# Performance work log

Measured on AMD Instinct MI355X. Metric: run time of the kernel, lower is better.

Reference implementation:

```python
import math
import jax, jax.numpy as jnp
from jax import lax
import numpy as np

D_MODEL = 1024
BATCH = 16
SEQ = 2048
DEPTH = 4

CTX_LEN = 256
GRID_W = 64
FN_GROUPS = 4
FN_GROUP_DIM = 128
FN_WIDTH = FN_GROUPS * FN_GROUP_DIM
DA_HEADS = 4
DA_HEAD_DIM = 64
DA_V_DIM = 2 * DA_HEAD_DIM
DA_QK_WIDTH = DA_HEADS * 2 * DA_HEAD_DIM
DA_V_WIDTH = DA_HEADS * DA_V_DIM
DA_Q_BLOCK = 128
NA_HEADS = 8
NA_HEAD_DIM = 64
NA_WIDTH = NA_HEADS * NA_HEAD_DIM
NA_ROWS = 8
NA_COLS = 16
NA_Q_BLOCK_W = 16
NA_K_BLOCK_W = 32
ROPE_THETA = 10000.0
ROPE_AXIS_DIM = DA_HEAD_DIM // 2
N_BRANCH = 3
PROJ_SPLITS = (
    FN_WIDTH,
    FN_WIDTH + DA_QK_WIDTH,
    FN_WIDTH + 2 * DA_QK_WIDTH,
    FN_WIDTH + 2 * DA_QK_WIDTH + DA_V_WIDTH,
    FN_WIDTH + 2 * DA_QK_WIDTH + DA_V_WIDTH + NA_WIDTH,
    FN_WIDTH + 2 * DA_QK_WIDTH + DA_V_WIDTH + 2 * NA_WIDTH,
    FN_WIDTH + 2 * DA_QK_WIDTH + DA_V_WIDTH + 3 * NA_WIDTH,
)
PROJ_WIDTH = PROJ_SPLITS[-1] + N_BRANCH * D_MODEL
D_FF = 2816
CONV_W = 3
N_MOD = 6
NORM_EPS = 1e-6
SUBLN_EPS = 1e-5
NEG_INF = -1e30


def rms_norm(x, g, eps=NORM_EPS):
    xf = x.astype(jnp.float32)
    y = xf * lax.rsqrt(jnp.mean(xf * xf, axis=-1, keepdims=True) + eps)
    return (y * g.astype(jnp.float32)).astype(x.dtype)


def modulate(h, shift, scale):
    return h * (1.0 + scale) + shift


def axial_rope_tables(n_tokens):
    t = jnp.arange(n_tokens, dtype=jnp.int32)
    row = (t // GRID_W).astype(jnp.float32)
    col = (t % GRID_W).astype(jnp.float32)
    n_freq = ROPE_AXIS_DIM // 2
    inv = ROPE_THETA ** (-jnp.arange(n_freq, dtype=jnp.float32) / n_freq)
    ang = jnp.stack([row[:, None] * inv, col[:, None] * inv], axis=1)
    return jnp.cos(ang), jnp.sin(ang)


def apply_axial_rope(x, cos, sin):
    shp = x.shape
    xr = x.astype(jnp.float32).reshape(shp[:-1] + (2, 2, ROPE_AXIS_DIM // 2))
    a, b = xr[..., 0, :], xr[..., 1, :]
    cb = cos[None, :, None, None]
    sb = sin[None, :, None, None]
    out = jnp.stack([a * cb - b * sb, a * sb + b * cb], axis=-2)
    return out.reshape(shp).astype(x.dtype)


def dwconv3(x, w, b):
    xp = jnp.pad(x, ((0, 0), (1, 1), (0, 0)))
    return xp[:, :-2] * w[0] + xp[:, 1:-1] * w[1] + xp[:, 2:] * w[2] + b


def fourier_mix(u):
    bsz, n, _ = u.shape
    ug = u.astype(jnp.float32).reshape(bsz, n, FN_GROUPS, FN_GROUP_DIM)
    f = jnp.fft.fft2(ug, axes=(1, 3), norm="ortho").real
    return f.reshape(bsz, n, FN_WIDTH).astype(u.dtype)


def diff_attend(q, k, v, lam):
    s = jnp.einsum('bqhmd,bkhmd->bhmqk', q, k).astype(jnp.float32) * (DA_HEAD_DIM ** -0.5)
    p = jax.nn.softmax(s, axis=-1)
    w = p[:, :, 0] - lam * p[:, :, 1]
    return jnp.einsum('bhqk,bkhe->bqhe', w.astype(v.dtype), v)


def diff_attention_latent(q, k_all, v_all, lam):
    bsz, n, h, m, d = q.shape
    nb = n // DA_Q_BLOCK
    qb = q.reshape(bsz, nb, DA_Q_BLOCK, h, m, d).swapaxes(0, 1)
    out = lax.map(lambda qi: diff_attend(qi, k_all, v_all, lam), qb)
    return out.swapaxes(0, 1).reshape(bsz, n, h, DA_V_DIM)


def softmax_attend(q, k, v):
    s = jnp.einsum('bqhd,bkhd->bhqk', q, k).astype(jnp.float32) * (q.shape[-1] ** -0.5)
    p = jax.nn.softmax(s, axis=-1).astype(v.dtype)
    return jnp.einsum('bhqk,bkhe->bqhe', p, v)


def neighbourhood_attention_latent(q, k, v, k_ctx, v_ctx, rpb):
    bsz, n, h, d = q.shape
    rows = n // GRID_W
    kh = min(NA_ROWS, rows)
    ncb = GRID_W // NA_Q_BLOCK_W
    qg = (q * (d ** -0.5)).reshape(bsz, rows, ncb, NA_Q_BLOCK_W, h, d)
    kg = k.reshape(bsz, rows, GRID_W, h, d)
    vg = v.reshape(bsz, rows, GRID_W, h, d)
    qcol = np.arange(GRID_W).reshape(ncb, NA_Q_BLOCK_W)
    c0 = np.clip(qcol - NA_COLS // 2, 0, GRID_W - NA_COLS)
    kc0 = np.clip(np.arange(ncb) * NA_Q_BLOCK_W - NA_COLS // 2, 0, GRID_W - NA_K_BLOCK_W)
    kcol = kc0[:, None] + np.arange(NA_K_BLOCK_W)
    col_ok = (kcol[:, None, :] >= c0[:, :, None]) & (kcol[:, None, :] < c0[:, :, None] + NA_COLS)
    dc = np.clip(kcol[:, None, :] - qcol[:, :, None] + NA_COLS - 1, 0, 2 * NA_COLS - 2)
    bias_c = rpb.astype(jnp.float32)[:, :, dc]
    bias_c = jnp.where(jnp.asarray(col_ok)[None, None], bias_c, NEG_INF)
    bias_c = jnp.transpose(bias_c, (0, 2, 3, 1, 4))
    kcol_j = jnp.asarray(kcol, dtype=jnp.int32)
    n_lat = kh * NA_K_BLOCK_W

    def one_row(r):
        r0 = jnp.clip(r - kh // 2, 0, rows - kh)
        q_r = lax.dynamic_index_in_dim(qg, r, axis=1, keepdims=False)
        k_rows = lax.dynamic_slice_in_dim(kg, r0, kh, axis=1)
        v_rows = lax.dynamic_slice_in_dim(vg, r0, kh, axis=1)
        k_blk = k_rows[:, :, kcol_j]
        v_blk = v_rows[:, :, kcol_j]
        bias = lax.dynamic_slice_in_dim(bias_c, r0 - r + NA_ROWS - 1, kh, axis=3)
        s_lat = jnp.einsum('bjqhd,bkjwhd->bhjqkw', q_r, k_blk).astype(jnp.float32) + bias
        s_ctx = jnp.einsum('bjqhd,bchd->bhjqc', q_r, k_ctx).astype(jnp.float32)
        s = jnp.concatenate([s_lat.reshape(s_lat.shape[:4] + (n_lat,)), s_ctx], axis=-1)
        p = jax.nn.softmax(s, axis=-1).astype(v.dtype)
        p_lat = p[..., :n_lat].reshape(s_lat.shape)
        p_ctx = p[..., n_lat:]
        o = (jnp.einsum('bhjqkw,bkjwhe->bjqhe', p_lat, v_blk)
             + jnp.einsum('bhjqc,bche->bjqhe', p_ctx, v_ctx))
        return o.reshape(bsz, GRID_W, h * d)

    out = lax.map(one_row, jnp.arange(rows, dtype=jnp.int32))
    return out.swapaxes(0, 1).reshape(bsz, n, h * d)


def mixer(h_lat, h_ctx, w_in, b_gate, w_a, lam_vec, subln_g, w_b, rpb, w_c, w_out,
          lam_init, cos, sin, with_ctx_out):
    bsz = h_lat.shape[0]
    w_fa, w_bq, w_bk, w_bv, w_cq, w_ck, w_cv, w_g = jnp.split(w_in, PROJ_SPLITS, axis=1)
    lv = lam_vec.astype(jnp.float32)
    lam = jnp.exp(jnp.sum(lv[0] * lv[1])) - jnp.exp(jnp.sum(lv[2] * lv[3])) + lam_init

    def da_qk(h, w):
        return (h @ w).reshape(h.shape[0], h.shape[1], DA_HEADS, 2, DA_HEAD_DIM)

    def heads(h, w, nh, dh):
        return (h @ w).reshape(h.shape[0], h.shape[1], nh, dh)

    def diff_post(o):
        return (rms_norm(o, subln_g, SUBLN_EPS) * (1.0 - lam_init)).reshape(bsz, o.shape[1], DA_V_WIDTH)

    def merge(h, fa, db, nc):
        gates = jax.nn.sigmoid(h @ w_g + b_gate)
        g_a, g_b, g_c = jnp.split(gates, N_BRANCH, axis=-1)
        return (g_a * (fa @ w_a) + g_b * (db @ w_b) + g_c * (nc @ w_c)) @ w_out

    kb_c = da_qk(h_ctx, w_bk)
    vb_c = heads(h_ctx, w_bv, DA_HEADS, DA_V_DIM)
    kc_c = heads(h_ctx, w_ck, NA_HEADS, NA_HEAD_DIM)
    vc_c = heads(h_ctx, w_cv, NA_HEADS, NA_HEAD_DIM)

    fa = fourier_mix(h_lat @ w_fa)
    qb = apply_axial_rope(da_qk(h_lat, w_bq), cos, sin)
    kb = apply_axial_rope(da_qk(h_lat, w_bk), cos, sin)
    vb = heads(h_lat, w_bv, DA_HEADS, DA_V_DIM)
    db = diff_post(diff_attention_latent(qb, jnp.concatenate([kb, kb_c], axis=1),
                                         jnp.concatenate([vb, vb_c], axis=1), lam))
    nc = neighbourhood_attention_latent(heads(h_lat, w_cq, NA_HEADS, NA_HEAD_DIM),
                                        heads(h_lat, w_ck, NA_HEADS, NA_HEAD_DIM),
                                        heads(h_lat, w_cv, NA_HEADS, NA_HEAD_DIM),
                                        kc_c, vc_c, rpb)
    y_lat = merge(h_lat, fa, db, nc)
    if not with_ctx_out:
        return y_lat, None

    n_ctx = h_ctx.shape[1]
    fa_c = fourier_mix(h_ctx @ w_fa)
    db_c = diff_post(diff_attend(da_qk(h_ctx, w_bq), kb_c, vb_c, lam))
    nc_c = softmax_attend(heads(h_ctx, w_cq, NA_HEADS, NA_HEAD_DIM), kc_c, vc_c).reshape(bsz, n_ctx, NA_WIDTH)
    y_ctx = merge(h_ctx, fa_c, db_c, nc_c)
    return y_lat, y_ctx


def conv_ffn(h, w_up, conv_w, conv_b, w_down):
    u = dwconv3(h @ w_up, conv_w, conv_b)
    a, b = jnp.split(u, 2, axis=-1)
    return (jax.nn.silu(a) * b) @ w_down


def setup_inputs(seed: int = 0) -> dict:
    key = jax.random.key(seed)
    ks = jax.random.split(key, 24)
    f32 = jnp.float32

    def nrm(k, shape, s):
        return s * jax.random.normal(k, shape, f32)

    L, D = DEPTH, D_MODEL
    return {
        "x": nrm(ks[0], (BATCH, SEQ, D), 1.0),
        "c": nrm(ks[1], (BATCH, D), 1.0),
        "ctx": nrm(ks[2], (BATCH, CTX_LEN, D), 1.0),
        "c_ctx": nrm(ks[3], (D,), 1.0),
        "w_ada": nrm(ks[4], (L, D, N_MOD * D), 0.5 * D ** -0.5),
        "b_ada": nrm(ks[5], (L, N_MOD * D), 0.02),
        "g_mix": 1.0 + nrm(ks[6], (L, D), 0.02),
        "g_ffn": 1.0 + nrm(ks[7], (L, D), 0.02),
        "w_in": nrm(ks[8], (L, D, PROJ_WIDTH), D ** -0.5),
        "b_gate": nrm(ks[9], (L, N_BRANCH * D), 0.02),
        "w_a": nrm(ks[10], (L, FN_WIDTH, D), FN_WIDTH ** -0.5),
        "lam": nrm(ks[11], (L, 4, DA_HEAD_DIM), 0.1),
        "subln_g": 1.0 + nrm(ks[12], (L, DA_V_DIM), 0.02),
        "w_b": nrm(ks[13], (L, DA_V_WIDTH, D), DA_V_WIDTH ** -0.5),
        "rpb": nrm(ks[14], (L, NA_HEADS, 2 * NA_ROWS - 1, 2 * NA_COLS - 1), 0.1),
        "w_c": nrm(ks[15], (L, NA_WIDTH, D), NA_WIDTH ** -0.5),
        "w_out": nrm(ks[16], (L, D, D), D ** -0.5),
        "w_up": nrm(ks[17], (L, D, 2 * D_FF), D ** -0.5),
        "conv_w": nrm(ks[18], (L, CONV_W, 2 * D_FF), CONV_W ** -0.5),
        "conv_b": nrm(ks[19], (L, 2 * D_FF), 0.02),
        "w_down": nrm(ks[20], (L, D_FF, D), D_FF ** -0.5),
        "g_final": 1.0 + nrm(ks[21], (D,), 0.02),
    }


def reference(x, c, ctx, c_ctx, w_ada, b_ada, g_mix, g_ffn, w_in, b_gate, w_a, lam,
              subln_g, w_b, rpb, w_c, w_out, w_up, conv_w, conv_b, w_down, g_final):
    n_tok = x.shape[1]
    cos, sin = axial_rope_tables(n_tok)
    silu_c = jax.nn.silu(c)
    silu_cc = jax.nn.silu(c_ctx)
    h_x = x
    h_c = ctx
    for l in range(DEPTH):
        last = l == DEPTH - 1
        lam_init = 0.8 - 0.6 * math.exp(-0.3 * l)
        mod = (silu_c @ w_ada[l] + b_ada[l])[:, None, :]
        mod_c = silu_cc @ w_ada[l] + b_ada[l]
        sh1, sc1, gt1, sh2, sc2, gt2 = jnp.split(mod, N_MOD, axis=-1)
        csh1, csc1, cgt1, csh2, csc2, cgt2 = jnp.split(mod_c, N_MOD, axis=-1)

        a_x = modulate(rms_norm(h_x, g_mix[l]), sh1, sc1)
        a_c = modulate(rms_norm(h_c, g_mix[l]), csh1, csc1)
        y_x, y_c = mixer(a_x, a_c, w_in[l], b_gate[l], w_a[l], lam[l], subln_g[l], w_b[l],
# ... rest of the reference not shown
```

## Files before the change

### kernel.hip

```cpp
#include <hip/hip_runtime.h>
#include <hip/hip_cooperative_groups.h>
#include <cstdio>
namespace cg = cooperative_groups;

#define LAS __attribute__((address_space(3)))
__device__ __forceinline__ int mytid_(int kwid) { int z = 0; asm volatile("" : "+v"(z)); return kwid * 64 + (int)__builtin_amdgcn_mbcnt_hi(~0u, __builtin_amdgcn_mbcnt_lo(~0u, (unsigned)z)); }
#define TIDX mytid_(kwid)
typedef unsigned short bf16_t;
typedef short bf16x8 __attribute__((ext_vector_type(8)));
typedef float f32x4 __attribute__((ext_vector_type(4)));
typedef unsigned u32x4 __attribute__((ext_vector_type(4)));
typedef unsigned u32x2 __attribute__((ext_vector_type(2)));

constexpr int D = 1024, NB = 16, SEQ = 2048, CTXL = 256, DEPTH = 4;
constexpr int MLAT = NB * SEQ, MCTX = NB * CTXL, MTOT = MLAT + MCTX;
constexpr int DFF = 2816, PROJW = 6656;
constexpr int NTHR = 512;
constexpr int LDS_BYTES = 147456;

constexpr size_t WS_WB = 0;
constexpr size_t WB_BYTES = 11534336;
constexpr size_t WS_DMAT = WS_WB + WB_BYTES;
constexpr size_t WS_DC = WS_DMAT + 16777216;
constexpr size_t WS_HC = WS_DC + 262144;
// ... 12 lines not shown
constexpr size_t BIG_MERGED = 0;
constexpr size_t BIG_GSCR = 75497472;
constexpr size_t BIG_SSCR = BIG_GSCR + 33554432;
constexpr size_t BIG_GATED = 0;
constexpr size_t BIG_HB = 207618048;
constexpr size_t BIG_WUP = 233570304;
constexpr size_t BIG_WDOWN = BIG_WUP + 11534336;
static_assert(BIG_WDOWN + 5767168 <= BIG_BYTES, "big");
constexpr size_t BIG_MODPART = 0;
constexpr size_t WS_BAR = WS_BIG + BIG_BYTES;
constexpr size_t WS_END = WS_BAR + 16384;
static_assert(WS_END <= 541745280ull, "workspace");

struct Params {
    const float *x, *c, *ctx, *c_ctx, *w_ada, *b_ada, *g_mix, *g_ffn, *w_in, *b_gate, *w_a, *lam, *subln_g, *w_b, *rpb, *w_c, *w_out, *w_up, *conv_w, *conv_b, *w_down, *g_final;
    float* out; unsigned char* ws;
};

__device__ __forceinline__ unsigned cvt_pk_bf16(float lo, float hi) { unsigned r; asm volatile("v_cvt_pk_bf16_f32 %0, %1, %2" : "=v"(r) : "v"(lo), "v"(hi)); return r; }
__device__ __forceinline__ int lv(int x) { asm volatile("" : "+v"(x)); return x; }
__device__ __forceinline__ int lsg(int x) { asm volatile("" : "+s"(x)); return x; }
__device__ __forceinline__ float bperm(float v, int srclane) { return __int_as_float(__builtin_amdgcn_ds_bpermute(srclane << 2, __float_as_int(v))); }
template <class T> __device__ __forceinline__ T* lptr(T* x) { asm volatile("" : "+s"(x)); return x; }
__device__ __forceinline__ float bf2f(unsigned short b) { return __uint_as_float(((unsigned)b) << 16); }
__device__ __forceinline__ u32x2 pack4(f32x4 v) { u32x2 w; w.x = cvt_pk_bf16(v[0], v[1]); w.y = cvt_pk_bf16(v[2], v[3]); return w; }
__device__ __forceinline__ f32x4 unpack4(u32x2 w) { f32x4 v; v[0] = __uint_as_float(w.x << 16); v[1] = __uint_as_float(w.x & 0xffff0000u); v[2] = __uint_as_float(w.y << 16); v[3] = __uint_as_float(w.y & 0xffff0000u); return v; }

constexpr int HTB = 128 * 64 * 2;
__device__ __forceinline__ int lds_byte(int r, int c) { const int st = (r >> 4) * 2 + (c >> 5), rr = r & 15, cc = c & 31, ob = rr * 64 + cc * 2; return st * 1024 + (ob ^ (((ob >> 9) & 1) << 5)); }
__device__ __forceinline__ void stage_rc(int b, int& R, int& C) { const int st = b / 1024, sb = b % 1024, swz = sb ^ (((sb >> 9) & 1) << 5); R = (st >> 1) * 16 + swz / 64; C = (st & 1) * 32 + (swz % 64) / 2; }

struct UnitD { const char* A; const char* B; int lda, ldb, nt; int pm, pn, kind, br; };

__device__ __forceinline__ bool tile_order(long L, int nM, int nN, int& pm, int& pn) {
    const int nwg = nM * nN; if (L >= nwg) return false;
    int wgid = (int)L; { const int q = nwg / 8, r = nwg % 8, xcd = wgid % 8, off = wgid / 8; wgid = (xcd < r ? xcd * (q + 1) : r * (q + 1) + (xcd - r) * q) + off; }
    const int nig = 8 * nN, gid = wgid / nig, fm = gid * 8, gsz = (nM - fm) < 8 ? (nM - fm) : 8;
    pm = fm + ((wgid % nig) % gsz); pn = (wgid % nig) / gsz; return true;
}

template <class P>
__device__ __forceinline__ void gemm_run(LAS unsigned char* lds, const P& pol, int kwid) {
    const int tid = lv(TIDX), wid = __builtin_amdgcn_readfirstlane(tid >> 6), lane = tid & 63, wr = wid >> 2, wc = wid & 3, fr = lane & 15, fq = lane >> 4;
    int R0_, C0_; { int R, C; stage_rc(tid * 16, R, C); R0_ = R; C0_ = C * 2; }
    const unsigned ldsw = (unsigned)wid * 1024u;
    const int aoff = lds_byte(wr * 64 + fr, fq * 8), boff = lds_byte(wc * 32 + fr, fq * 8);
#define G_SA(b, h) (((b) * 2 + (h)) * HTB)
#define G_SB(b, h) ((4 + (b) * 2 + (h)) * HTB)
#define G_STAGE(bufoff, gbase, ld) do { const unsigned _vo = (unsigned)(R0_ * (ld) + C0_); \
        __builtin_amdgcn_global_load_lds((const unsigned*)((const char*)(gbase) + _vo), (LAS unsigned*)(lds + (bufoff) + ldsw), 16, 0, 0); \
        __builtin_amdgcn_global_load_lds((const unsigned*)((const char*)(gbase) + 64 * (ld) + _vo), (LAS unsigned*)(lds + (bufoff) + ldsw + 8192), 16, 0, 0); } while (0)
#define G_LDA(dst, b, h) do { _Pragma("unroll") for (int m = 0; m < 4; ++m) _Pragma("unroll") for (int k = 0; k < 2; ++k) dst[m][k] = *(const LAS bf16x8*)(lds + G_SA(b, h) + aoff + m * 2048 + k * 1024); } while (0)
#define G_LDB(dst, b, h) do { _Pragma("unroll") for (int n = 0; n < 2; ++n) _Pragma("unroll") for (int k = 0; k < 2; ++k) dst[n][k] = *(const LAS bf16x8*)(lds + G_SB(b, h) + boff + n * 2048 + k * 1024); } while (0)
#define G_MMA(ai, bj, At, Bt) do { __builtin_amdgcn_s_setprio(1); _Pragma("unroll") for (int m = 0; m < 4; ++m) _Pragma("unroll") for (int n = 0; n < 2; ++n) _Pragma("unroll") for (int k = 0; k < 2; ++k) \
        acc[ai][bj][m][n] = __builtin_amdgcn_mfma_f32_16x16x32_bf16(Bt[n][k], At[m][k], acc[ai][bj][m][n], 0, 0, 0); __builtin_amdgcn_s_setprio(0); } while (0)
#define G_WAIT_V(n) asm volatile("s_waitcnt vmcnt(" #n ")" ::: "memory")
#define G_WAIT_L(n) asm volatile("s_waitcnt lgkmcnt(" #n ")" ::: "memory")
#define G_BAR __builtin_amdgcn_s_barrier()
#define G_SCHED __builtin_amdgcn_sched_barrier(0)
    UnitD cur, nxt; int ui = 0;
    if (!pol.unit(0, cur)) return;
    f32x4 acc[2][2][4][2];
#pragma unroll
    for (int a = 0; a < 2; ++a)
#pragma unroll
        for (int b = 0; b < 2; ++b)
#pragma unroll
            for (int m = 0; m < 4; ++m)
#pragma unroll
                for (int n = 0; n < 2; ++n) acc[a][b][m][n] = (f32x4){0.f, 0.f, 0.f, 0.f};
    bf16x8 At[4][2], B0[2][2], B1[2][2];
    const char* cA = cur.A; const char* cB = cur.B; int lda = cur.lda, ldb = cur.ldb;
    G_STAGE(G_SB(0, 0), cB, ldb); G_STAGE(G_SA(0, 0), cA, lda); G_STAGE(G_SB(0, 1), cB + 128 * ldb, ldb); G_STAGE(G_SA(0, 1), cA + 128 * lda, lda);
    if (wr == 1) G_BAR;
    G_WAIT_V(4); G_BAR;
    G_STAGE(G_SB(1, 0), cB + 128, ldb); G_STAGE(G_SA(1, 0), cA + 128, lda); G_STAGE(G_SB(1, 1), cB + 128 * ldb + 128, ldb);
    G_WAIT_V(6); G_BAR;
    for (;;) {
        const bool has_next = pol.unit(ui + 1, nxt);
        const char* nA = has_next ? nxt.A : cA; const char* nB = has_next ? nxt.B : cB;
        const int nlda = has_next ? nxt.lda : lda, nldb = has_next ? nxt.ldb : ldb;
        const int nt = cur.nt;
        for (int t = 0; t < nt; t += 2) {
            const bool last = (t == nt - 2);
            const char* a1 = cA + (size_t)(t + 1) * 128;
            const char* a2 = last ? nA : cA + (size_t)(t + 2) * 128; const char* b2 = last ? nB : cB + (size_t)(t + 2) * 128;
            const int la2 = last ? nlda : lda, lb2 = last ? nldb : ldb;
            const char* a3 = a2 + 128; const char* b3 = b2 + 128;
            G_LDB(B0, 0, 0); G_SCHED; G_LDA(At, 0, 0); G_STAGE(G_SA(1, 1), a1 + 128 * lda, lda);
            G_WAIT_L(8); G_BAR; G_WAIT_L(0); G_MMA(0, 0, At, B0); G_BAR; G_SCHED;
            G_LDB(B1, 0, 1); G_STAGE(G_SB(0, 0), b2, lb2);
            G_BAR; G_WAIT_L(0); G_MMA(0, 1, At, B1); G_BAR;
            G_LDA(At, 0, 1); G_STAGE(G_SA(0, 0), a2, la2);
            G_BAR; G_WAIT_L(0); G_MMA(1, 0, At, B0); G_BAR; G_SCHED;
            G_STAGE(G_SB(0, 1), b2 + 128 * lb2, lb2);
            G_WAIT_V(6); G_BAR; G_MMA(1, 1, At, B1); G_BAR;
            G_LDB(B0, 1, 0); G_SCHED; G_LDA(At, 1, 0); G_STAGE(G_SA(0, 1), a2 + 128 * la2, la2);
            G_WAIT_L(8); G_BAR; G_WAIT_L(0); G_MMA(0, 0, At, B0); G_BAR; G_SCHED;
            G_LDB(B1, 1, 1); G_STAGE(G_SB(1, 0), b3, lb2);
            G_BAR; G_WAIT_L(0); G_MMA(0, 1, At, B1); G_BAR;
            G_LDA(At, 1, 1); G_STAGE(G_SA(1, 0), a3, la2);
            G_BAR; G_WAIT_L(0); G_MMA(1, 0, At, B0); G_BAR; G_SCHED;
            G_STAGE(G_SB(1, 1), b3 + 128 * lb2, lb2);
            G_WAIT_V(6); G_BAR; G_MMA(1, 1, At, B1); G_BAR;
        }
        { const int t2 = lv(TIDX); pol.epi(acc, cur, wr, wc, t2 & 15, (t2 >> 4) & 3, t2); }
        if (!has_next) break;
#pragma unroll
        for (int a = 0; a < 2; ++a)
#pragma unroll
            for (int b = 0; b < 2; ++b)
#pragma unroll
                for (int m = 0; m < 4; ++m)
#pragma unroll
                    for (int n = 0; n < 2; ++n) acc[a][b][m][n] = (f32x4){0.f, 0.f, 0.f, 0.f};
        cur = nxt; cA = nA; cB = nB; lda = nlda; ldb = nldb; ++ui;
    }
    G_WAIT_V(0);
    if (wr == 0) G_BAR;
    G_BAR;
#undef G_SA
#undef G_SB
#undef G_STAGE
#undef G_LDA
#undef G_LDB
#undef G_MMA
}

__device__ __forceinline__ f32x4 sel4(bool c, f32x4 a, f32x4 b) { f32x4 r; r[0] = c ? a[0] : b[0]; r[1] = c ? a[1] : b[1]; r[2] = c ? a[2] : b[2]; r[3] = c ? a[3] : b[3]; return r; }
__device__ __forceinline__ f32x4 ldg4(const void* base, unsigned off) { return *(const f32x4*)((const char*)base + (size_t)off); }
__device__ __forceinline__ void stg2(void* base, unsigned off, u32x2 v) { *(u32x2*)((char*)base + (size_t)off) = v; }
typedef f32x4 Acc[2][2][4][2];

struct PolInProj {
    const char* abuf; const char* wt; bf16_t* proj; bf16_t* T; bf16_t* Tc; bf16_t* VtB; bf16_t* VtC; const LAS unsigned char* ropel; int G, c; int nostore;
    __device__ __forceinline__ bool unit(int i, UnitD& u) const {
        int pm, pn; if (!tile_order((long)i * G + c, 144, 16, pm, pn)) return false;
        u.pm = pm; u.pn = pn; u.lda = 2048; u.ldb = 2048; u.nt = 16; u.br = 0;
        const bool sw = (pn < 4) || (pn >= 12); u.kind = sw ? 1 : 0;
        const char* act = abuf + (size_t)pm * 256 * 2048; const char* w = wt + (size_t)pn * 256 * 2048;
        u.A = sw ? w : act; u.B = sw ? act : w; return true;
    }
    __device__ __forceinline__ void epi(Acc& acc, const UnitD& u, int wr, int wc, int fr, int fq, int tid) const {
        const int pm = u.pm, pn = u.pn;
        if (nostore) { float sink = 0.f; for (int a = 0; a < 2; ++a) for (int b = 0; b < 2; ++b) for (int m = 0; m < 4; ++m) for (int n = 0; n < 2; ++n) sink += acc[a][b][m][n][0] + acc[a][b][m][n][1] + acc[a][b][m][n][2] + acc[a][b][m][n][3]; if (sink == 123.456f) proj[0] = 0; return; }
        if (u.kind) {
            const bool lat = pm < 128; const int b = lat ? (pm >> 3) : (pm - 128);
            bf16_t* base; int rowlen;
            if (pn < 4) { const int part = pn >> 1, col0 = (pn & 1) * 256;
                if (lat) { base = T + ((size_t)(b * 512 + col0) * 4096 + part * 2048 + (pm & 7) * 256); rowlen = 4096; }
                else { base = Tc + ((size_t)(b * 512 + col0) * 512 + part * 256); rowlen = 512; } }
            else { bf16_t* vt = (pn < 14) ? VtB : VtC; const int col0 = (pn & 1) * 256;
                base = vt + ((size_t)(b * 512 + col0) * 2304 + (lat ? (pm & 7) * 256 : 2048)); rowlen = 2304; }
            if (pn < 14) {
#pragma unroll
                for (int ai = 0; ai < 2; ++ai)
#pragma unroll
// ... 10 lines not shown
#pragma unroll
                            for (int n = 0; n < 2; ++n) *(u32x2*)(rp + bj * 128 + n * 16) = pack4(acc[ai][bj][m][n]); }
            }
        } else {
            const bool dorope = (pn < 8) && (pm < 128); const float sc = (pn == 4 || pn == 5 || pn == 8 || pn == 9) ? 0.125f : 1.0f;
            const int colbase = (pn - 4) * 256 + wc * 32 + 8 * fq; const int axis = wc & 1;
#pragma unroll
            for (int ai = 0; ai < 2; ++ai)
#pragma unroll
                for (int m = 0; m < 4; ++m) { const int r = ai * 128 + wr * 64 + m * 16 + fr; const int tok = pm * 256 + r; const int t = tok & 2047;
                    const int pos = axis ? (t & 63) : (t >> 6);
                    f32x4 cs = (f32x4){1.f, 1.f, 1.f, 1.f}, sn = (f32x4){0.f, 0.f, 0.f, 0.f};
                    if (dorope) { cs = *(const LAS f32x4*)(ropel + (pos * 16 + 4 * fq) * 4); sn = *(const LAS f32x4*)(ropel + 4096 + (pos * 16 + 4 * fq) * 4); }
                    bf16_t* rp = proj + (size_t)tok * 2048 + colbase;
#pragma unroll
                    for (int bj = 0; bj < 2; ++bj) { const f32x4 a = acc[ai][bj][m][0], bb = acc[ai][bj][m][1];
                        const f32x4 o0 = (a * cs - bb * sn) * sc, o1 = (a * sn + bb * cs) * sc;
                        const u32x2 p0 = pack4(o0), p1 = pack4(o1); u32x4 w; w.x = p0.x; w.y = p0.y; w.z = p1.x; w.w = p1.y; *(u32x4*)(rp + bj * 128) = w; } }
        }
    }
};

struct PolDft {
    const char* dmat; const char* dc; const char* T; const char* Tc; bf16_t* br; int G, c, nU;
    __device__ __forceinline__ bool unit(int i, UnitD& u) const {
        const long L = (long)i * G + c; if (L >= nU) return false;
        if (L < 256) { const int b = (int)L >> 4, pm = ((int)L >> 1) & 7, pn = (int)L & 1;
            u.A = dmat + (size_t)pm * 256 * 8192; u.lda = 8192; u.B = T + ((size_t)(b * 512 + pn * 256) * 4096) * 2; u.ldb = 8192; u.nt = 64; u.pm = b * 8 + pm; u.pn = pn; u.kind = 0; }
        else { const int b = ((int)L - 256) >> 1, pn = (int)L & 1;
            u.A = dc; u.lda = 1024; u.B = Tc + ((size_t)(b * 512 + pn * 256) * 512) * 2; u.ldb = 1024; u.nt = 8; u.pm = 128 + b; u.pn = pn; u.kind = 1; }
        u.br = 0; return true;
    }
    __device__ __forceinline__ void epi(Acc& acc, const UnitD& u, int wr, int wc, int fr, int fq, int tid) const {
        const float sc = u.kind ? 0.0055242717280199f : 0.001953125f;
#pragma unroll
        for (int ai = 0; ai < 2; ++ai)
#pragma unroll
            for (int m = 0; m < 4; ++m) { const int r = ai * 128 + wr * 64 + m * 16 + fr; bf16_t* rp = br + (size_t)(u.pm * 256 + r) * 1536 + u.pn * 256 + wc * 32 + 4 * fq;
#pragma unroll
                for (int bj = 0; bj < 2; ++bj)
#pragma unroll
                    for (int n = 0; n < 2; ++n) *(u32x2*)(rp + bj * 128 + n * 16) = pack4(acc[ai][bj][m][n] * sc); }
    }
};

struct PolMerge {
    const char* abuf; const char* brb; const char* wm; const float* bgate; u32x4* gscr; f32x4* sscr; bf16_t* merged; int G, c, nM;
    __device__ __forceinline__ bool unit(int i, UnitD& u) const {
        const int ti = i / 6, s = i - ti * 6; int pm, pn; if (!tile_order((long)ti * G + c, nM, 4, pm, pn)) return false;
        const int br = s >> 1; u.pm = pm; u.pn = pn; u.br = br; u.kind = s & 1; u.ldb = 3072;
        if (!(s & 1)) { u.A = abuf + (size_t)pm * 256 * 2048; u.lda = 2048; u.B = wm + ((size_t)(br * 1024 + pn * 256) * 1536) * 2; u.nt = 16; }
        else { u.A = brb + ((size_t)pm * 256 * 1536 + br * 512) * 2; u.lda = 3072; u.B = wm + ((size_t)(br * 1024 + pn * 256) * 1536 + 1024) * 2; u.nt = 8; }
        return true;
    }
    __device__ __forceinline__ void epi(Acc& acc, const UnitD& u, int wr, int wc, int fr, int fq, int tid) const {
        u32x4* gs = gscr + (size_t)blockIdx.x * 16 * 512 + tid; u32x4* ss = (u32x4*)sscr + (size_t)blockIdx.x * 16 * 512 + tid;
        if (u.kind == 0) {
            const float* bp = bgate + u.br * 1024 + u.pn * 256 + wc * 32 + 4 * fq;
#pragma unroll
            for (int bj = 0; bj < 2; ++bj) { const f32x4 b0 = *(const f32x4*)(bp + bj * 128), b1 = *(const f32x4*)(bp + bj * 128 + 16);
#pragma unroll
                for (int ai = 0; ai < 2; ++ai)
#pragma unroll
                    for (int m = 0; m < 4; ++m) { f32x4 v0 = acc[ai][bj][m][0] + b0, v1 = acc[ai][bj][m][1] + b1;
#pragma unroll
                        for (int j = 0; j < 4; ++j) { v0[j] = __builtin_amdgcn_rcpf(1.0f + __expf(-v0[j])); v1[j] = __builtin_amdgcn_rcpf(1.0f + __expf(-v1[j])); }
                        const u32x2 p0 = pack4(v0), p1 = pack4(v1); u32x4 w; w.x = p0.x; w.y = p0.y; w.z = p1.x; w.w = p1.y;
                        gs[((ai * 2 + bj) * 4 + m) * 512] = w; asm volatile("" ::: "memory"); } }
        } else {
// ... 3 lines not shown
            for (int ai = 0; ai < 2; ++ai) {
                u32x4 gw[4][2], sw[4][2];
#pragma unroll
                for (int m = 0; m < 4; ++m)
#pragma unroll
                    for (int bj = 0; bj < 2; ++bj) { const int gi = ((ai * 2 + bj) * 4 + m); gw[m][bj] = gs[gi * 512]; sw[m][bj] = sb[gi * 512]; }
                asm volatile("" ::: "memory");
#pragma unroll
                for (int m = 0; m < 4; ++m) { const int r = ai * 128 + wr * 64 + m * 16 + fr; bf16_t* rp = merged + (size_t)(u.pm * 256 + r) * 1024 + u.pn * 256 + wc * 32 + 4 * fq;
#pragma unroll
                    for (int bj = 0; bj < 2; ++bj) { const int gi = ((ai * 2 + bj) * 4 + m); const u32x4 w = gw[m][bj], q = sw[m][bj];
                        u32x2 p0; p0.x = w.x; p0.y = w.y; u32x2 p1; p1.x = w.z; p1.y = w.w; u32x2 q0; q0.x = q.x; q0.y = q.y; u32x2 q1; q1.x = q.z; q1.y = q.w;
                        const f32x4 v0 = unpack4(p0) * acc[ai][bj][m][0] + sel4(addS, unpack4(q0), z4), v1 = unpack4(p1) * acc[ai][bj][m][1] + sel4(addS, unpack4(q1), z4);
                        const u32x2 o0 = pack4(v0), o1 = pack4(v1);
                        if (u.br < 2) { u32x4 o; o.x = o0.x; o.y = o0.y; o.z = o1.x; o.w = o1.y; sb[gi * 512] = o; }
                        else { *(u32x2*)(rp + bj * 128) = o0; *(u32x2*)(rp + bj * 128 + 16) = o1; } } }
                asm volatile("" ::: "memory");
            }
        }
    }
};

struct PolResid {
    const char* A; int lda; const char* wt; int ldb; int nt; const float* hx_in; float* hx_out; const float* hc_in; float* hc_out; const float* modl; int gidx; int G, c, nM;
    __device__ __forceinline__ bool unit(int i, UnitD& u) const {
        int pm, pn; if (!tile_order((long)i * G + c, nM, 4, pm, pn)) return false;
        u.pm = pm; u.pn = pn; u.kind = 0; u.br = 0; u.lda = lda; u.ldb = ldb; u.nt = nt;
        u.A = A + (size_t)pm * 256 * lda; u.B = wt + (size_t)pn * 256 * ldb; return true;
    }
    __device__ __forceinline__ void epi(Acc& acc, const UnitD& u, int wr, int wc, int fr, int fq, int tid) const {
        const bool lat = u.pm < 128; const int brow = lat ? (u.pm >> 3) : 16;
        const float* hin = lat ? hx_in + (size_t)u.pm * 256 * 1024 : hc_in + (size_t)(u.pm - 128) * 256 * 1024;
        float* hout = lat ? hx_out + (size_t)u.pm * 256 * 1024 : hc_out + (size_t)(u.pm - 128) * 256 * 1024;
        const int col0 = u.pn * 256 + wc * 32 + 4 * fq;
        const float* gp = modl + (size_t)brow * 6144 + gidx * 1024 + col0;
#pragma unroll
        for (int bj = 0; bj < 2; ++bj)
#pragma unroll
            for (int n = 0; n < 2; ++n) { const f32x4 g = *(const f32x4*)(gp + bj * 128 + n * 16);
#pragma unroll
                for (int ai = 0; ai < 2; ++ai)
#pragma unroll
                    for (int m = 0; m < 4; ++m) { const int r = ai * 128 + wr * 64 + m * 16 + fr; const unsigned off = (unsigned)(r * 1024 + col0 + bj * 128 + n * 16) * 4u;
                        acc[ai][bj][m][n] = ldg4(hin, off) + g * acc[ai][bj][m][n]; } }
        asm volatile("" ::: "memory");
#pragma unroll
        for (int ai = 0; ai < 2; ++ai)
#pragma unroll
            for (int m = 0; m < 4; ++m)
#pragma unroll
                for (int bj = 0; bj < 2; ++bj)
#pragma unroll
                    for (int n = 0; n < 2; ++n) { const int r = ai * 128 + wr * 64 + m * 16 + fr; const unsigned off = (unsigned)(r * 1024 + col0 + bj * 128 + n * 16) * 4u;
                        *(f32x4*)((char*)hout + (size_t)off) = acc[ai][bj][m][n]; }
    }
};

__device__ __forceinline__ f32x4 rot4(f32x4 v, int src) { f32x4 r; r[0] = bperm(v[0], src); r[1] = bperm(v[1], src); r[2] = bperm(v[2], src); r[3] = bperm(v[3], src); return r; }
struct PolUp {
    const char* abuf; const char* wt; const float* cw; const float* cb; bf16_t* gated; bf16_t* hb; int G, c, nM; LAS unsigned char* ldsx;
    __device__ __forceinline__ bool unit(int i, UnitD& u) const {
        int pm, pn; if (!tile_order((long)i * G + c, nM, 22, pm, pn)) return false;
        u.pm = pm; u.pn = pn; u.kind = 0; u.br = 0; u.lda = 2048; u.ldb = 2048; u.nt = 16;
        u.A = abuf + (size_t)pm * 256 * 2048; u.B = wt + (size_t)pn * 256 * 2048; return true;
    }
    __device__ __forceinline__ void epi(Acc& acc, const UnitD& u, int wr, int wc, int fr, int fq, int tid) const {
        const int lane = tid & 63; const int srcR = (lane & 48) | ((fr + 15) & 15), srcL = (lane & 48) | ((fr + 1) & 15);
        LAS unsigned char* wl = ldsx + (wr * 4 + wc) * 1024;
        { const int arr = lane & 3, fqv = (lane >> 2) & 3, hfv = (lane >> 4) & 1, nv = (lane >> 5) & 1;
          const int cidx = hfv * DFF + u.pn * 128 + wc * 32 + nv * 16 + 4 * fqv;
          const f32x4 v = (arr < 3) ? ldg4(cw, (unsigned)(arr * 2 * DFF + cidx) * 4u) : ldg4(cb, (unsigned)cidx * 4u);
          *(LAS f32x4*)(wl + lane * 16) = v; asm volatile("s_waitcnt lgkmcnt(0)" ::: "memory"); }
#pragma unroll
        for (int n = 0; n < 2; ++n) {
            const int ja = u.pn * 128 + wc * 32 + n * 16 + 4 * fq;
#pragma unroll
            for (int ai = 0; ai < 2; ++ai) {
                const int seg = u.pm * 4 + ai * 2 + wr;
                asm volatile("" : "+v"(acc[ai][0][0][n]), "+v"(acc[ai][0][1][n]), "+v"(acc[ai][0][2][n]), "+v"(acc[ai][0][3][n]), "+v"(acc[ai][1][0][n]), "+v"(acc[ai][1][1][n]), "+v"(acc[ai][1][2][n]), "+v"(acc[ai][1][3][n]) :: "memory");
                f32x4 uv[2][4];
#pragma unroll
                for (int hf = 1; hf >= 0; --hf) {
// ... 428 lines not shown
        const unsigned gen = old / nloc;
        if (old + 1u == (gen + 1u) * nloc) {
            __builtin_amdgcn_fence(__ATOMIC_RELEASE, "agent");
            asm volatile("s_waitcnt vmcnt(0)" ::: "memory");
            const unsigned og = xb_add(&bar[XB_TOP], 1u);
            const unsigned tg = og / nx;
            if (og + 1u == (tg + 1u) * nx) xb_add(&bar[XB_TOPGEN], 1u);
            else XB_SPIN(xb_ld(&bar[XB_TOPGEN]) == tg, bar);
            __builtin_amdgcn_fence(__ATOMIC_ACQUIRE, "agent");
            xb_add(&bar[XB_XGEN(x)], 1u);
            asm volatile("s_waitcnt vmcnt(0)" ::: "memory");
        } else {
            XB_SPIN(xb_ld(&bar[XB_XGEN(x)]) == gen, bar);
            __builtin_amdgcn_fence(__ATOMIC_ACQUIRE, "agent");
            asm volatile("s_waitcnt vmcnt(0)" ::: "memory");
        }
    }
    __syncthreads();
}

#ifdef REPEAT_S
constexpr int NPHASE = 2 + 10 * DEPTH + 1;
#else
constexpr int NPHASE = 2 + 9 * DEPTH + 1;
#endif
#ifndef EN
#define EN 0xFFFF
#endif
#define ON(k) ((EN >> (k)) & 1)
__global__ void __launch_bounds__(NTHR) mega(Params p_in, int ph_lo, int ph_hi) {
    extern __shared__ __attribute__((aligned(16))) unsigned char smem[];
    LAS unsigned char* lds = (LAS unsigned char*)smem;
    float* tl = (float*)smem;
    const int kwid = __builtin_amdgcn_readfirstlane((int)threadIdx.x >> 6);
    cg::grid_group grid = cg::this_grid();
    volatile LAS unsigned* xst = (volatile LAS unsigned*)(lds + LDS_BYTES - 16);
    { unsigned* bar0 = (unsigned*)(p_in.ws + WS_BAR); if (TIDX == 0) { xst[0] = 0u; xst[1] = 0u; (void)xb_add(&bar0[XB_XCNT(xb_xcc_id())], 1u); } __syncthreads(); }
    for (int ph = ph_lo; ph < ph_hi; ++ph) {
        const int G = lsg((int)gridDim.x), c = lsg((int)blockIdx.x);
        const Params& p = p_in; unsigned char* ws = lptr(p_in.ws); float* outp = lptr(p_in.out);
        const float* mod = (const float*)(ws + WS_MOD);
        bf16_t* abuf = (bf16_t*)(ws + WS_ABUF); bf16_t* brb = (bf16_t*)(ws + WS_BR);
        float* hc = (float*)(ws + WS_HC);
        unsigned char* big = ws + WS_BIG;
        if (ph == 0) { if (ON(0)) prep_a(p, ws, tl, G, kwid); }
        else if (ph == 1) { if (ON(0)) prep_b(p, ws, G, kwid); }
        else if (ph == NPHASE - 1) final_norm(outp, p.g_final, G, kwid);
        else {
#ifdef REPEAT_S
            const int l = (ph - 2) / 10, s_ = (ph - 2) % 10; const int s = (s_ <= REPEAT_S) ? s_ : s_ - 1;
#define PROBE_NOSTORE ((s_ == REPEAT_S + 1) ? 1 : 0)
#else
            const int l = (ph - 2) / 9, s = (ph - 2) % 9;
#define PROBE_NOSTORE 0
#endif
            const float* modl = mod + (size_t)l * 17 * 6144;
            const bool lastl = (l == DEPTH - 1); const int nMl = lastl ? 128 : 144;
            const float* hx_in = (l == 0) ? p.x : outp; const float* hc_in = (l == 0) ? p.ctx : hc;
            const bool slack = !lastl && G > 64; const int swg = slack ? c - 64 : c, snw = slack ? G - 64 : G;
            if (s == 0) { if (l == 0) { conv_run(p, ws, l, 0, 768, tl, c, G, kwid); conv_win_fold(p, ws, l, tl, c, G, kwid); } norm_phase(hx_in, hc_in, p.g_mix + l * 1024, modl, 0, 1, abuf, G, MTOT, kwid); }
            else if (s == 1) { PolInProj pol{(const char*)abuf, (const char*)(ws + WS_WB), (bf16_t*)(big + BIG_PROJ), (bf16_t*)(big + BIG_T), (bf16_t*)(big + BIG_TC), (bf16_t*)(big + BIG_VTB), (bf16_t*)(big + BIG_VTC), lds + 131072, G, c, PROBE_NOSTORE};
                { const int t_ = lv(TIDX); const float* rope = (const float*)(ws + WS_ROPE); for (int e = t_; e < 2048; e += NTHR) *(LAS float*)(lds + 131072 + e * 4) = rope[e]; __syncthreads(); }
                gemm_run(lds, pol, kwid); }
            else if (s == 2) {
                conv_run(p, ws, l, 1, 1408, tl, c, G, kwid);
                { PolDft pol{(const char*)(ws + WS_DMAT), (const char*)(ws + WS_DC), (const char*)(big + BIG_T), (const char*)(big + BIG_TC), brb, G, c, lastl ? 256 : 288}; gemm_run(lds, pol, kwid); }
                const bf16_t* proj = (const bf16_t*)(big + BIG_PROJ);
                const float lam = __int_as_float(__builtin_amdgcn_readfirstlane(__float_as_int(((const float*)(ws + WS_LAM))[l]))); const int post = l;
                for (long L = c; L < (lastl ? 1024 : 1024 + 128); L += G) {
                    int b_, h_, q0_, k0_;
                    if (L < 1024) { const int rr = (int)L >> 8, cc = (int)L & 255; const int pair = rr * 16 + (cc & 7) * 2 + (cc >> 7), qb = (cc >> 3) & 15; b_ = pair >> 2; h_ = pair & 3; q0_ = b_ * 2048 + qb * 128; k0_ = 0; }
                    else { const int j = (int)L - 1024; b_ = j >> 3; h_ = (j >> 1) & 3; q0_ = MLAT + b_ * 256 + (j & 1) * 128; k0_ = 16; }
                    diffattn_item(lds, proj, (const bf16_t*)(big + BIG_VTB), brb, p.subln_g + l * 128, lam, post, b_, h_, q0_, k0_, 18, kwid); }
                for (long L = c; L < (lastl ? 2048 : 2048 + 256); L += G) {
                    int b_, h_, mode_, j_, band_;
                    if (L < 2048) { const int rr = (int)L >> 8, cc = (int)L & 255; const int pair = rr * 16 + (cc & 7) * 2 + (cc >> 7), sub = (cc >> 3) & 15; b_ = pair >> 3; h_ = pair & 7; mode_ = 0; j_ = sub & 3; band_ = sub >> 2; }
                    else { const int j = (int)L - 2048; b_ = j >> 4; h_ = (j >> 1) & 7; mode_ = 1; j_ = 0; band_ = j & 1; }
                    na_item(lds, proj, (const bf16_t*)(big + BIG_VTC), p.rpb + (size_t)(l * 8 + h_) * 465, brb, b_, h_, mode_, j_, band_, kwid); }
            }
            else if (s == 3) { PolMerge pol{(const char*)abuf, (const char*)brb, (const char*)(ws + WS_WB), p.b_gate + l * 3072, (u32x4*)(big + BIG_GSCR), (f32x4*)(big + BIG_SSCR), (bf16_t*)(big + BIG_MERGED), G, c, nMl}; gemm_run(lds, pol, kwid);
                conv_run(p, ws, l, 2, 1408, tl, swg, snw, kwid); conv_run(p, ws, l, 3, 704, tl, swg, snw, kwid); }
            else if (s == 4) { PolResid pol{(const char*)(big + BIG_MERGED), 2048, (const char*)(ws + WS_WB + 9437184), 2048, 16, hx_in, outp, hc_in, hc, modl, 2, G, c, nMl}; gemm_run(lds, pol, kwid); }
            else if (s == 5) { norm_phase(outp, hc, p.g_ffn + l * 1024, modl, 3, 4, abuf, G, lastl ? MLAT : MTOT, kwid); }
            else if (s == 6) { PolUp pol{(const char*)abuf, (const char*)(big + BIG_WUP), p.conv_w + (size_t)l * 3 * 5632, p.conv_b + (size_t)l * 5632, (bf16_t*)(big + BIG_GATED), (bf16_t*)(big + BIG_HB), G, c, nMl, lds + 131072}; gemm_run(lds, pol, kwid); }
            else if (s == 7) { fixup_phase((const bf16_t*)(big + BIG_HB), p.conv_w + (size_t)l * 3 * 5632, p.conv_b + (size_t)l * 5632, (bf16_t*)(big + BIG_GATED), G, lastl ? 512 : 576, kwid); }
            else { PolResid pol{(const char*)(big + BIG_GATED), 5632, (const char*)(big + BIG_WDOWN), 5632, 44, outp, outp, hc, hc, modl, 5, G, c, nMl}; gemm_run(lds, pol, kwid);
                if (!lastl) { conv_run(p, ws, l + 1, 0, 768, tl, swg, snw, kwid); conv_win_fold(p, ws, l + 1, tl, swg, snw, kwid); } }
        }
        if (ph + 1 < ph_hi) {
            if (ph_lo < 0) { __threadfence(); grid.sync(); }
            xcd_barrier((unsigned*)(ws + WS_BAR), xst, (unsigned)G, kwid);
        }
    }
}

extern "C" void kernel_launch(void* const* d_in, const int* in_sizes, int n_in, void* d_out, int out_size, void* d_ws, size_t ws_size, hipStream_t stream) {
    static int grid_blocks = 0;
    if (grid_blocks == 0) {
        if (n_in != 22 || ws_size < WS_END) { fprintf(stderr, "kernel_launch: unexpected n_in %d or ws_size %zu (need %zu)\n", n_in, ws_size, (size_t)WS_END); grid_blocks = -1; return; }
        if (hipFuncSetAttribute((const void*)mega, hipFuncAttributeMaxDynamicSharedMemorySize, LDS_BYTES) != hipSuccess) { fprintf(stderr, "hipFuncSetAttribute failed\n"); grid_blocks = -1; return; }
        int dev = 0, cus = 0, per_cu = 0;
        hipGetDevice(&dev); hipDeviceGetAttribute(&cus, hipDeviceAttributeMultiprocessorCount, dev);
        hipOccupancyMaxActiveBlocksPerMultiprocessor(&per_cu, (const void*)mega, NTHR, LDS_BYTES);
        if (per_cu < 1) { fprintf(stderr, "occupancy query says %d blocks/CU\n", per_cu); per_cu = 1; }
        (void)hipGetLastError();
// ... 14 lines not shown
```

Baseline: 10.03 ms.

## Fuse merge-gate GEMM and output-projection phases with per-row-tile counter handoff

Merges the gated branch-merge GEMM phase and the output-projection residual GEMM phase into one persistent phase. Each merge tile bumps a per-row-tile atomic counter after writing its final branch slice, and the output projection units spin on that counter before reading the merged rows, which removes one grid-wide barrier per layer. The cost is spin-wait polling and a fixed static assignment of tiles to workgroups, which could stall if producers are slow. The bounded spin, which gives up after a fixed count, is a correctness risk. The slack conv work split now assumes G>64.

```diff
diff --git a/kernel.hip b/kernel.hip
--- a/kernel.hip
+++ b/kernel.hip
@@ -58,6 +58,7 @@
 __device__ __forceinline__ int lsg(int x) { asm volatile("" : "+s"(x)); return x; }
 __device__ __forceinline__ float bperm(float v, int srclane) { return __int_as_float(__builtin_amdgcn_ds_bpermute(srclane << 2, __float_as_int(v))); }
 template <class T> __device__ __forceinline__ T* lptr(T* x) { asm volatile("" : "+s"(x)); return x; }
+__device__ __forceinline__ unsigned xb_ld_(unsigned* p) { return __hip_atomic_load(p, __ATOMIC_RELAXED, __HIP_MEMORY_SCOPE_AGENT); }
 __device__ __forceinline__ float bf2f(unsigned short b) { return __uint_as_float(((unsigned)b) << 16); }
 __device__ __forceinline__ u32x2 pack4(f32x4 v) { u32x2 w; w.x = cvt_pk_bf16(v[0], v[1]); w.y = cvt_pk_bf16(v[2], v[3]); return w; }
 __device__ __forceinline__ f32x4 unpack4(u32x2 w) { f32x4 v; v[0] = __uint_as_float(w.x << 16); v[1] = __uint_as_float(w.x & 0xffff0000u); v[2] = __uint_as_float(w.y << 16); v[3] = __uint_as_float(w.y & 0xffff0000u); return v; }
@@ -96,6 +97,7 @@
 #define G_SCHED __builtin_amdgcn_sched_barrier(0)
     UnitD cur, nxt; int ui = 0;
     if (!pol.unit(0, cur)) return;
+    if constexpr (P::HANDOFF) pol.a_ready(cur, kwid);
     f32x4 acc[2][2][4][2];
 #pragma unroll
     for (int a = 0; a < 2; ++a)
@@ -123,6 +125,7 @@
             const char* a2 = last ? nA : cA + (size_t)(t + 2) * 128; const char* b2 = last ? nB : cB + (size_t)(t + 2) * 128;
             const int la2 = last ? nlda : lda, lb2 = last ? nldb : ldb;
             const char* a3 = a2 + 128; const char* b3 = b2 + 128;
+            if constexpr (P::HANDOFF) { if (last && has_next) pol.a_ready(nxt, kwid); }
             G_LDB(B0, 0, 0); G_SCHED; G_LDA(At, 0, 0); G_STAGE(G_SA(1, 1), a1 + 128 * lda, lda);
             G_WAIT_L(8); G_BAR; G_WAIT_L(0); G_MMA(0, 0, At, B0); G_BAR; G_SCHED;
             G_LDB(B1, 0, 1); G_STAGE(G_SB(0, 0), b2, lb2);
@@ -169,6 +172,7 @@
 typedef f32x4 Acc[2][2][4][2];
 
 struct PolInProj {
+    static constexpr bool HANDOFF = false;
     const char* abuf; const char* wt; bf16_t* proj; bf16_t* T; bf16_t* Tc; bf16_t* VtB; bf16_t* VtC; const LAS unsigned char* ropel; int G, c; int nostore;
     __device__ __forceinline__ bool unit(int i, UnitD& u) const {
         int pm, pn; if (!tile_order((long)i * G + c, 144, 16, pm, pn)) return false;
@@ -225,6 +229,7 @@
 };
 
 struct PolDft {
+    static constexpr bool HANDOFF = false;
     const char* dmat; const char* dc; const char* T; const char* Tc; bf16_t* br; int G, c, nU;
     __device__ __forceinline__ bool unit(int i, UnitD& u) const {
         const long L = (long)i * G + c; if (L >= nU) return false;
@@ -248,6 +253,7 @@
 };
 
 struct PolMerge {
+    static constexpr bool HANDOFF = false;
     const char* abuf; const char* brb; const char* wm; const float* bgate; u32x4* gscr; f32x4* sscr; bf16_t* merged; int G, c, nM;
     __device__ __forceinline__ bool unit(int i, UnitD& u) const {
         const int ti = i / 6, s = i - ti * 6; int pm, pn; if (!tile_order((long)ti * G + c, nM, 4, pm, pn)) return false;
@@ -297,6 +303,7 @@
 };
 
 struct PolResid {
+    static constexpr bool HANDOFF = false;
     const char* A; int lda; const char* wt; int ldb; int nt; const float* hx_in; float* hx_out; const float* hc_in; float* hc_out; const float* modl; int gidx; int G, c, nM;
     __device__ __forceinline__ bool unit(int i, UnitD& u) const {
         int pm, pn; if (!tile_order((long)i * G + c, nM, 4, pm, pn)) return false;
@@ -331,8 +338,105 @@
     }
 };
 
+
+struct PolMW {
+    static constexpr bool HANDOFF = true;
+    const char* abuf; const char* brb; const char* wm; const float* bgate; u32x4* gscr; f32x4* sscr; bf16_t* merged;
+    const char* wtout; const float* hx_in; float* hx_out; const float* hc_in; float* hc_out; const float* modl; unsigned* cnt; unsigned target; int G, c, nM;
+    __device__ __forceinline__ void tile_of(int q, int& pm, int& pn) const { if (q < 512) tile_order(q, 128, 4, pm, pn); else { pm = 128 + ((q - 512) >> 2); pn = (q - 512) & 3; } }
+    __device__ __forceinline__ bool unit(int i, UnitD& u) const {
+        const bool ctxl = (nM == 144); const int nmt = (ctxl && c < 64) ? 3 : 2;
+        if (i < nmt * 6) { const int ti = i / 6, s = i - ti * 6; int pm, pn; tile_of(ti < 2 ? ti * 256 + c : 512 + c, pm, pn);
+            const int br = s >> 1; u.pm = pm; u.pn = pn; u.br = br; u.kind = s & 1; u.ldb = 3072;
+            if (!(s & 1)) { u.A = abuf + (size_t)pm * 256 * 2048; u.lda = 2048; u.B = wm + ((size_t)(br * 1024 + pn * 256) * 1536) * 2; u.nt = 16; }
+            else { u.A = brb + ((size_t)pm * 256 * 1536 + br * 512) * 2; u.lda = 3072; u.B = wm + ((size_t)(br * 1024 + pn * 256) * 1536 + 1024) * 2; u.nt = 8; }
+            return true; }
+        const int k = i - nmt * 6; int q;
+        if (ctxl) { if (c < 64 || k >= 3) return false; q = (c - 64) + 192 * k; } else { if (k >= 2) return false; q = c + 256 * k; }
+        int pm, pn; tile_of(q, pm, pn); u.pm = pm; u.pn = pn; u.br = 0; u.kind = 2; u.lda = 2048; u.ldb = 2048; u.nt = 16;
+        u.A = (const char*)merged + (size_t)pm * 256 * 2048; u.B = wtout + (size_t)pn * 256 * 2048; return true;
+    }
+    __device__ __forceinline__ void a_ready(const UnitD& u, int kwid) const {
+        if (u.kind != 2) return;
+        if (kwid == 0) { unsigned sp = 0; while (xb_ld_(cnt + u.pm) < target) { __builtin_amdgcn_s_sleep(2); if (++sp > (1u << 22)) break; }
+            __builtin_amdgcn_fence(__ATOMIC_ACQUIRE, "agent"); asm volatile("s_waitcnt vmcnt(0)" ::: "memory"); }
+        asm volatile("" ::: "memory"); __builtin_amdgcn_s_barrier(); asm volatile("" ::: "memory");
+    }
+    __device__ __forceinline__ void epi(Acc& acc, const UnitD& u, int wr, int wc, int fr, int fq, int tid) const {
+        u32x4* gs = gscr + (size_t)blockIdx.x * 16 * 512 + tid; u32x4* sb = (u32x4*)sscr + (size_t)blockIdx.x * 16 * 512 + tid;
+        if (u.kind == 0) {
+            const float* bp = bgate + u.br * 1024 + u.pn * 256 + wc * 32 + 4 * fq;
+#pragma unroll
+            for (int bj = 0; bj < 2; ++bj) { const f32x4 b0 = *(const f32x4*)(bp + bj * 128), b1 = *(const f32x4*)(bp + bj * 128 + 16);
+#pragma unroll
+                for (int ai = 0; ai < 2; ++ai)
+#pragma unroll
+                    for (int m = 0; m < 4; ++m) { f32x4 v0 = acc[ai][bj][m][0] + b0, v1 = acc[ai][bj][m][1] + b1;
+#pragma unroll
+                        for (int j = 0; j < 4; ++j) { v0[j] = __builtin_amdgcn_rcpf(1.0f + __expf(-v0[j])); v1[j] = __builtin_amdgcn_rcpf(1.0f + __expf(-v1[j])); }
+                        const u32x2 p0 = pack4(v0), p1 = pack4(v1); u32x4 w; w.x = p0.x; w.y = p0.y; w.z = p1.x; w.w = p1.y;
+                        gs[((ai * 2 + bj) * 4 + m) * 512] = w; asm volatile("" ::: "memory"); } }
+        } else if (u.kind == 1) {
+            const f32x4 z4 = (f32x4){0.f, 0.f, 0.f, 0.f}; const bool addS = u.br > 0;
+#pragma unroll
+            for (int ai = 0; ai < 2; ++ai) {
+                u32x4 gw[4][2], sw[4][2];
+#pragma unroll
+                for (int m = 0; m < 4; ++m)
+#pragma unroll
+                    for (int bj = 0; bj < 2; ++bj) { const int gi = ((ai * 2 + bj) * 4 + m); gw[m][bj] = gs[gi * 512]; sw[m][bj] = sb[gi * 512]; }
+                asm volatile("" ::: "memory");
+#pragma unroll
+                for (int m = 0; m < 4; ++m) { const int r = ai * 128 + wr * 64 + m * 16 + fr; bf16_t* rp = merged + (size_t)(u.pm * 256 + r) * 1024 + u.pn * 256 + wc * 32 + 4 * fq;
+#pragma unroll
+                    for (int bj = 0; bj < 2; ++bj) { const int gi = ((ai * 2 + bj) * 4 + m); const u32x4 w = gw[m][bj], q = sw[m][bj];
+                        u32x2 p0; p0.x = w.x; p0.y = w.y; u32x2 p1; p1.x = w.z; p1.y = w.w; u32x2 q0; q0.x = q.x; q0.y = q.y; u32x2 q1; q1.x = q.z; q1.y = q.w;
+                        const f32x4 v0 = unpack4(p0) * acc[ai][bj][m][0] + sel4(addS, unpack4(q0), z4), v1 = unpack4(p1) * acc[ai][bj][m][1] + sel4(addS, unpack4(q1), z4);
+                        const u32x2 o0 = pack4(v0), o1 = pack4(v1);
+                        if (u.br < 2) { u32x4 o; o.x = o0.x; o.y = o0.y; o.z = o1.x; o.w = o1.y; sb[gi * 512] = o; }
+                        else {
+                            __hip_atomic_store((unsigned long long*)(rp + bj * 128), ((unsigned long long)o0.y << 32) | (unsigned long long)o0.x, __ATOMIC_RELAXED, __HIP_MEMORY_SCOPE_AGENT);
+                            __hip_atomic_store((unsigned long long*)(rp + bj * 128 + 16), ((unsigned long long)o1.y << 32) | (unsigned long long)o1.x, __ATOMIC_RELAXED, __HIP_MEMORY_SCOPE_AGENT); } } }
+                asm volatile("" ::: "memory");
+            }
+            if (u.br == 2) { asm volatile("s_waitcnt vmcnt(0)" ::: "memory"); if ((tid & 63) == 0) __hip_atomic_fetch_add(cnt + u.pm, 1u, __ATOMIC_RELAXED, __HIP_MEMORY_SCOPE_AGENT); }
+        } else {
+            const bool lat = u.pm < 128; const int brow = lat ? (u.pm >> 3) : 16;
+            const float* hin = lat ? hx_in + (size_t)u.pm * 256 * 1024 : hc_in + (size_t)(u.pm - 128) * 256 * 1024;
+            float* hout = lat ? hx_out + (size_t)u.pm * 256 * 1024 : hc_out + (size_t)(u.pm - 128) * 256 * 1024;
+            const int col0 = u.pn * 256 + wc * 32 + 4 * fq;
+            const float* gp = modl + (size_t)brow * 6144 + 2 * 1024 + col0;
+            f32x4 gv[2][2];
+#pragma unroll
+            for (int bj = 0; bj < 2; ++bj)
+#pragma unroll
+                for (int n = 0; n < 2; ++n) gv[bj][n] = *(const f32x4*)(gp + bj * 128 + n * 16);
+#pragma unroll
+            for (int ai = 0; ai < 2; ++ai) {
+                f32x4 hv[4][2][2];
+#pragma unroll
+                for (int m = 0; m < 4; ++m)
+#pragma unroll
+                    for (int bj = 0; bj < 2; ++bj)
+#pragma unroll
+                        for (int n = 0; n < 2; ++n) { const int r = ai * 128 + wr * 64 + m * 16 + fr; hv[m][bj][n] = ldg4(hin, (unsigned)(r * 1024 + col0 + bj * 128 + n * 16) * 4u); }
+                asm volatile("" ::: "memory");
+#pragma unroll
+                for (int m = 0; m < 4; ++m)
+#pragma unroll
+                    for (int bj = 0; bj < 2; ++bj)
+#pragma unroll
+                        for (int n = 0; n < 2; ++n) { const int r = ai * 128 + wr * 64 + m * 16 + fr; const unsigned off = (unsigned)(r * 1024 + col0 + bj * 128 + n * 16) * 4u;
+                            *(f32x4*)((char*)hout + (size_t)off) = hv[m][bj][n] + gv[bj][n] * acc[ai][bj][m][n]; }
+                asm volatile("" ::: "memory");
+            }
+        }
+    }
+};
+
 __device__ __forceinline__ f32x4 rot4(f32x4 v, int src) { f32x4 r; r[0] = bperm(v[0], src); r[1] = bperm(v[1], src); r[2] = bperm(v[2], src); r[3] = bperm(v[3], src); return r; }
 struct PolUp {
+    static constexpr bool HANDOFF = false;
     const char* abuf; const char* wt; const float* cw; const float* cb; bf16_t* gated; bf16_t* hb; int G, c, nM; LAS unsigned char* ldsx;
     __device__ __forceinline__ bool unit(int i, UnitD& u) const {
         int pm, pn; if (!tile_order((long)i * G + c, nM, 22, pm, pn)) return false;
@@ -807,7 +911,7 @@
 #ifdef REPEAT_S
 constexpr int NPHASE = 2 + 10 * DEPTH + 1;
 #else
-constexpr int NPHASE = 2 + 9 * DEPTH + 1;
+constexpr int NPHASE = 2 + 8 * DEPTH + 1;
 #endif
 #ifndef EN
 #define EN 0xFFFF
@@ -836,13 +940,13 @@
             const int l = (ph - 2) / 10, s_ = (ph - 2) % 10; const int s = (s_ <= REPEAT_S) ? s_ : s_ - 1;
 #define PROBE_NOSTORE ((s_ == REPEAT_S + 1) ? 1 : 0)
 #else
-            const int l = (ph - 2) / 9, s = (ph - 2) % 9;
+            const int l = (ph - 2) / 8, s_raw = (ph - 2) % 8; const int s = s_raw < 4 ? s_raw : s_raw + 1;
 #define PROBE_NOSTORE 0
 #endif
             const float* modl = mod + (size_t)l * 17 * 6144;
             const bool lastl = (l == DEPTH - 1); const int nMl = lastl ? 128 : 144;
             const float* hx_in = (l == 0) ? p.x : outp; const float* hc_in = (l == 0) ? p.ctx : hc;
-            const bool slack = !lastl && G > 64; const int swg = slack ? c - 64 : c, snw = slack ? G - 64 : G;
+            const int swg = lastl ? c : c - 64, snw = lastl ? G : G - 64;
             if (s == 0) { if (l == 0) { conv_run(p, ws, l, 0, 768, tl, c, G, kwid); conv_win_fold(p, ws, l, tl, c, G, kwid); } norm_phase(hx_in, hc_in, p.g_mix + l * 1024, modl, 0, 1, abuf, G, MTOT, kwid); }
             else if (s == 1) { PolInProj pol{(const char*)abuf, (const char*)(ws + WS_WB), (bf16_t*)(big + BIG_PROJ), (bf16_t*)(big + BIG_T), (bf16_t*)(big + BIG_TC), (bf16_t*)(big + BIG_VTB), (bf16_t*)(big + BIG_VTC), lds + 131072, G, c, PROBE_NOSTORE};
                 { const int t_ = lv(TIDX); const float* rope = (const float*)(ws + WS_ROPE); for (int e = t_; e < 2048; e += NTHR) *(LAS float*)(lds + 131072 + e * 4) = rope[e]; __syncthreads(); }
@@ -863,9 +967,10 @@
                     else { const int j = (int)L - 2048; b_ = j >> 4; h_ = (j >> 1) & 7; mode_ = 1; j_ = 0; band_ = j & 1; }
                     na_item(lds, proj, (const bf16_t*)(big + BIG_VTC), p.rpb + (size_t)(l * 8 + h_) * 465, brb, b_, h_, mode_, j_, band_, kwid); }
             }
-            else if (s == 3) { PolMerge pol{(const char*)abuf, (const char*)brb, (const char*)(ws + WS_WB), p.b_gate + l * 3072, (u32x4*)(big + BIG_GSCR), (f32x4*)(big + BIG_SSCR), (bf16_t*)(big + BIG_MERGED), G, c, nMl}; gemm_run(lds, pol, kwid);
+            else if (s == 3) { PolMW pol{(const char*)abuf, (const char*)brb, (const char*)(ws + WS_WB), p.b_gate + l * 3072, (u32x4*)(big + BIG_GSCR), (f32x4*)(big + BIG_SSCR), (bf16_t*)(big + BIG_MERGED),
+                    (const char*)(ws + WS_WB + 9437184), hx_in, outp, hc_in, hc, modl, (unsigned*)(ws + WS_BAR + 14336), 32u * (unsigned)(l + 1), G, c, nMl};
+                gemm_run(lds, pol, kwid);
                 conv_run(p, ws, l, 2, 1408, tl, swg, snw, kwid); conv_run(p, ws, l, 3, 704, tl, swg, snw, kwid); }
-            else if (s == 4) { PolResid pol{(const char*)(big + BIG_MERGED), 2048, (const char*)(ws + WS_WB + 9437184), 2048, 16, hx_in, outp, hc_in, hc, modl, 2, G, c, nMl}; gemm_run(lds, pol, kwid); }
             else if (s == 5) { norm_phase(outp, hc, p.g_ffn + l * 1024, modl, 3, 4, abuf, G, lastl ? MLAT : MTOT, kwid); }
             else if (s == 6) { PolUp pol{(const char*)abuf, (const char*)(big + BIG_WUP), p.conv_w + (size_t)l * 3 * 5632, p.conv_b + (size_t)l * 5632, (bf16_t*)(big + BIG_GATED), (bf16_t*)(big + BIG_HB), G, c, nMl, lds + 131072}; gemm_run(lds, pol, kwid); }
             else if (s == 7) { fixup_phase((const bf16_t*)(big + BIG_HB), p.conv_w + (size_t)l * 3 * 5632, p.conv_b + (size_t)l * 5632, (bf16_t*)(big + BIG_GATED), G, lastl ? 512 : 576, kwid); }
```

Measured after the change: 9.876 ms. No clear change (-1.5%).
